# Kernel tuning notes

Hardware: AMD Instinct MI355X
Metric: run time of the kernel (lower is better)

The kernel has to match this reference:

```python
"""One inference step of a 1-layer hybrid streaming encoder (parallel head groups).

Layer: x += W_out [DiffAttn(h) ; ConformerConv(h)],  h = RMSNorm(x)  (one combined input projection W_in)
       x += relu(RMSNorm(x) W_up)^2 W_down;  final RMSNorm.
Frames are grouped in chunks of CHUNK=64; every mixer is chunk-causal.

Inputs:
  x_prompt   (BATCH, SEQ, D_MODEL)            first SEQ frames of BATCH new streams (positions 0..SEQ-1)
  x_sample   (DEC_BATCH, DEC_SEQ, D_MODEL)    next frames of DEC_BATCH running streams (positions PAST_LEN..)
  cache_k    (DEPTH, DEC_BATCH, PAST_LEN, N_HEADS_A, 2*HEAD_DIM_A)   [k1 | k2] rows of the differential attention
  cache_v    (DEPTH, DEC_BATCH, PAST_LEN, N_HEADS_A, V_DIM_A)
  state_conv (DEPTH, DEC_BATCH, CONV_WIDTH-1, WIDTH_B)               last GLU outputs feeding the depthwise conv
  weights (see setup_inputs)
Returns the tuple
  (y_prompt  (BATCH, SEQ, D_MODEL),
   y_sample  (DEC_BATCH, DEC_SEQ, D_MODEL),
   k_prompt  (DEPTH, BATCH, SEQ, N_HEADS_A, 2*HEAD_DIM_A),
   v_prompt  (DEPTH, BATCH, SEQ, N_HEADS_A, V_DIM_A),
   conv_prompt (DEPTH, BATCH, CONV_WIDTH-1, WIDTH_B),
   k_sample  (DEPTH, DEC_BATCH, DEC_SEQ, N_HEADS_A, 2*HEAD_DIM_A),
   v_sample  (DEPTH, DEC_BATCH, DEC_SEQ, N_HEADS_A, V_DIM_A),
   conv_sample (DEPTH, DEC_BATCH, CONV_WIDTH-1, WIDTH_B))
"""
import math
import jax, jax.numpy as jnp
from jax import lax

D_MODEL = 1024
BATCH = 16
SEQ = 2048
DEPTH = 1
DEC_BATCH = 32
DEC_SEQ = 32
PAST_LEN = 2048

CHUNK = 64
Q_BLOCK = 128
N_HEADS_A = D_MODEL // 256
HEAD_DIM_A = 64
V_DIM_A = 2 * HEAD_DIM_A
QK_WIDTH = N_HEADS_A * 2 * HEAD_DIM_A
WIDTH_A = N_HEADS_A * V_DIM_A
WIDTH_B = D_MODEL - WIDTH_A
A_COLS = 2 * QK_WIDTH + WIDTH_A
IN_COLS = A_COLS + 2 * WIDTH_B
CONV_WIDTH = 31
CONV_PAD = CONV_WIDTH - 1
D_FF = 4 * D_MODEL
N_BUCKETS = 32
MAX_DISTANCE = 128
EPS = 1e-6
NEG_INF = -1e30


def _rms_norm(x, g):
    xf = x.astype(jnp.float32)
    y = xf * lax.rsqrt(jnp.mean(xf * xf, axis=-1, keepdims=True) + EPS)
    return (y * g.astype(jnp.float32)).astype(x.dtype)


def _layer_norm(x, g, b):
    xf = x.astype(jnp.float32)
    mu = jnp.mean(xf, axis=-1, keepdims=True)
    var = jnp.mean(jnp.square(xf - mu), axis=-1, keepdims=True)
    y = (xf - mu) * lax.rsqrt(var + EPS)
    return (y * g.astype(jnp.float32) + b.astype(jnp.float32)).astype(x.dtype)


def _rel_bucket(rel):
    half = N_BUCKETS // 2
    max_exact = half // 2
    n = -rel
    ret = jnp.where(n < 0, half, 0)
    n = jnp.abs(n)
    nf = jnp.maximum(n, 1).astype(jnp.float32)
    large = max_exact + (jnp.log(nf / max_exact) / math.log(MAX_DISTANCE / max_exact)
                         * (half - max_exact)).astype(jnp.int32)
    large = jnp.minimum(large, half - 1)
    return ret + jnp.where(n < max_exact, n, large)


def _diff_attention(q, k, v, past_len, rel_bias, lam, subln_g, lam_init):
    B, T = q.shape[0], q.shape[1]
    n_keys = k.shape[1]
    scale = HEAD_DIM_A ** -0.5
    qh = q.reshape(B, T, N_HEADS_A, 2, HEAD_DIM_A) * scale
    kh = k.reshape(B, n_keys, N_HEADS_A, 2, HEAD_DIM_A)
    outs = []
    for start in range(0, T, Q_BLOCK):
        stop = min(start + Q_BLOCK, T)
        k_end = past_len + stop
        q_pos = past_len + jnp.arange(start, stop)
        k_pos = jnp.arange(k_end)
        bias = rel_bias[_rel_bucket(k_pos[None, :] - q_pos[:, None])]
        bias = jnp.transpose(bias, (2, 0, 1)).astype(jnp.float32)
        mask = (k_pos[None, :] // CHUNK) <= (q_pos[:, None] // CHUNK)
        s = jnp.einsum('bqhmd,bkhmd->bhmqk', qh[:, start:stop], kh[:, :k_end]).astype(jnp.float32)
        s = jnp.where(mask, s + bias[None, :, None], NEG_INF)
        p = jax.nn.softmax(s, axis=-1)
        attn = p[:, :, 0] - lam * p[:, :, 1]
        outs.append(jnp.einsum('bhqk,bkhd->bqhd', attn.astype(v.dtype), v[:, :k_end]))
    o = jnp.concatenate(outs, axis=1)
    o = _rms_norm(o, subln_g) * (1.0 - lam_init)
    return o.reshape(B, T, WIDTH_A)


def _causal_depthwise_conv(u_full, w_dw, b_dw):
    y = lax.conv_general_dilated(u_full, w_dw[:, None, :].astype(u_full.dtype), window_strides=(1,),
                                 padding='VALID', dimension_numbers=('NWC', 'WIO', 'NWC'),
                                 feature_group_count=WIDTH_B)
    return y + b_dw


def _layer(x, past_k, past_v, conv_prefix, rel_bias, lam_init, ln1_g, w_in, lq1, lk1, lq2, lk2,
           subln_g, w_dw, b_dw, cln_g, cln_b, w_out, ln2_g, w_up, w_down):
    B, T, _ = x.shape
    h = _rms_norm(x, ln1_g)
    proj = h @ w_in
    q = proj[..., :QK_WIDTH].reshape(B, T, N_HEADS_A, 2 * HEAD_DIM_A)
    k = proj[..., QK_WIDTH:2 * QK_WIDTH].reshape(B, T, N_HEADS_A, 2 * HEAD_DIM_A)
    v = proj[..., 2 * QK_WIDTH:A_COLS].reshape(B, T, N_HEADS_A, V_DIM_A)
    u = proj[..., A_COLS:A_COLS + WIDTH_B] * jax.nn.sigmoid(proj[..., A_COLS + WIDTH_B:])
    if past_k is None:
        past_len, k_all, v_all = 0, k, v
    else:
        past_len = past_k.shape[1]
        k_all = jnp.concatenate([past_k, k], axis=1)
        v_all = jnp.concatenate([past_v, v], axis=1)
    f32 = jnp.float32
    lam = (jnp.exp(jnp.sum(lq1.astype(f32) * lk1.astype(f32)))
           - jnp.exp(jnp.sum(lq2.astype(f32) * lk2.astype(f32))) + lam_init)
    a = _diff_attention(q, k_all, v_all, past_len, rel_bias, lam, subln_g, lam_init)
    u_full = jnp.concatenate([conv_prefix.astype(u.dtype), u], axis=1)
    c = _layer_norm(_causal_depthwise_conv(u_full, w_dw, b_dw), cln_g, cln_b)
    c = c * jax.nn.sigmoid(c)
    x = x + jnp.concatenate([a, c], axis=-1) @ w_out
    h2 = _rms_norm(x, ln2_g)
    x = x + jnp.square(jax.nn.relu(h2 @ w_up)) @ w_down
    return x, k, v, u_full[:, -CONV_PAD:]


def setup_inputs(seed: int = 0) -> dict:
    key = jax.random.key(seed)
    ks = jax.random.split(key, 24)
    n = jax.random.normal
    f = jnp.float32
    H = N_HEADS_A
    return {
        'x_prompt': n(ks[0], (BATCH, SEQ, D_MODEL), f),
        'x_sample': n(ks[1], (DEC_BATCH, DEC_SEQ, D_MODEL), f),
        'cache_k': n(ks[2], (DEPTH, DEC_BATCH, PAST_LEN, H, 2 * HEAD_DIM_A), f),
        'cache_v': n(ks[3], (DEPTH, DEC_BATCH, PAST_LEN, H, V_DIM_A), f),
        'state_conv': 0.5 * n(ks[4], (DEPTH, DEC_BATCH, CONV_PAD, WIDTH_B), f),
        'rel_bias': 0.5 * n(ks[5], (N_BUCKETS, H), f),
        'ln1_g': 1.0 + 0.05 * n(ks[6], (DEPTH, D_MODEL), f),
        'w_in': n(ks[7], (DEPTH, D_MODEL, IN_COLS), f) * D_MODEL ** -0.5,
        'lambda_q1': 0.1 * n(ks[8], (DEPTH, HEAD_DIM_A), f),
        'lambda_k1': 0.1 * n(ks[9], (DEPTH, HEAD_DIM_A), f),
        'lambda_q2': 0.1 * n(ks[10], (DEPTH, HEAD_DIM_A), f),
        'lambda_k2': 0.1 * n(ks[11], (DEPTH, HEAD_DIM_A), f),
        'subln_g': 1.0 + 0.05 * n(ks[12], (DEPTH, V_DIM_A), f),
        'w_dw': n(ks[13], (DEPTH, CONV_WIDTH, WIDTH_B), f) * CONV_WIDTH ** -0.5,
        'b_dw': 0.02 * n(ks[14], (DEPTH, WIDTH_B), f),
        'conv_ln_g': 1.0 + 0.05 * n(ks[15], (DEPTH, WIDTH_B), f),
        'conv_ln_b': 0.02 * n(ks[16], (DEPTH, WIDTH_B), f),
        'w_out': n(ks[17], (DEPTH, WIDTH_A + WIDTH_B, D_MODEL), f) * (WIDTH_A + WIDTH_B) ** -0.5,
        'ln2_g': 1.0 + 0.05 * n(ks[18], (DEPTH, D_MODEL), f),
        'w_up': n(ks[19], (DEPTH, D_MODEL, D_FF), f) * D_MODEL ** -0.5,
        'w_down': n(ks[20], (DEPTH, D_FF, D_MODEL), f) * D_FF ** -0.5,
        'ln_f_g': 1.0 + 0.05 * n(ks[21], (D_MODEL,), f),
    }


def reference(x_prompt, x_sample, cache_k, cache_v, state_conv, rel_bias, ln1_g, w_in,
              lambda_q1, lambda_k1, lambda_q2, lambda_k2, subln_g, w_dw, b_dw, conv_ln_g,
              conv_ln_b, w_out, ln2_g, w_up, w_down, ln_f_g):
    yp, ys = x_prompt, x_sample
    kp, vp, cp, ksm, vsm, csm = [], [], [], [], [], []
    for l in range(DEPTH):
        lam_init = 0.8 - 0.6 * math.exp(-0.3 * l)
        wts = (ln1_g[l], w_in[l], lambda_q1[l], lambda_k1[l], lambda_q2[l], lambda_k2[l],
               subln_g[l], w_dw[l], b_dw[l], conv_ln_g[l], conv_ln_b[l], w_out[l], ln2_g[l],
               w_up[l], w_down[l])
        zero_prefix = jnp.zeros((yp.shape[0], CONV_PAD, WIDTH_B), yp.dtype)
        yp, k1, v1, c1 = _layer(yp, None, None, zero_prefix, rel_bias, lam_init, *wts)
        ys, k2, v2, c2 = _layer(ys, cache_k[l], cache_v[l], state_conv[l], rel_bias, lam_init, *wts)
        kp.append(k1); vp.append(v1); cp.append(c1)
        ksm.append(k2); vsm.append(v2); csm.append(c2)
    yp = _rms_norm(yp, ln_f_g)
    ys = _rms_norm(ys, ln_f_g)
    return (yp, ys, jnp.stack(kp), jnp.stack(vp), jnp.stack(cp), jnp.stack(ksm), jnp.stack(vsm), jnp.stack(csm))
```

## Files before the change

kernel.hip:

```cpp
#include <hip/hip_runtime.h>
#include <hip/hip_bf16.h>
#include <cstdio>
#include <cstdint>
#include <cmath>
namespace pg8 {
#define PG8_LAS __attribute__((address_space(3)))
typedef unsigned short bf16_t;
typedef short bf16x8 __attribute__((ext_vector_type(8)));
typedef float f32x4 __attribute__((ext_vector_type(4)));
typedef unsigned u32x4 __attribute__((ext_vector_type(4)));
constexpr int BM = 256, BK = 64, HALF = 128, HTB = HALF * BK * 2  , STAGE_BYTES = 8 * HTB, NXCD = 8, WGM = 8;

__host__ __device__ __forceinline__ int lds_byte(int r, int c) { const int st = (r >> 4) * 2 + (c >> 5), rr = r & 15, cc = c & 31, ob = rr * 64 + cc * 2; return st * 1024 + (ob ^ (((ob >> 9) & 1) << 5)); }
__host__ __device__ __forceinline__ void stage_rc(int b, int& R, int& C) { const int st = b / 1024, sb = b % 1024, swz = sb ^ (((sb >> 9) & 1) << 5); R = (st >> 1) * 16 + swz / 64; C = (st & 1) * 32 + (swz % 64) / 2; }
__host__ __device__ __forceinline__ int perm32(int rho) { const int n = rho >> 4, i = rho & 15; return 8 * (i >> 2) + 4 * n + (i & 3); }

struct Unit { int pm, pn; };
struct Gemm { const bf16_t* A; const bf16_t* Bt; int M, N, K; };

struct StaticOrder {
    int nM, nN, nwg, G, c;
    __host__ __device__ void init(int M, int N, int G_, int c_) { nM = M / BM; nN = N / BM; nwg = nM * nN; G = G_; c = c_; }
    __host__ __device__ bool next(int i, Unit& u) const {
        const long L = (long)i * G + c; if (L >= nwg) return false;
        int wgid = (int)L; { const int q = nwg / NXCD, r = nwg % NXCD, xcd = wgid % NXCD, off = wgid / NXCD; wgid = (xcd < r ? xcd * (q + 1) : r * (q + 1) + (xcd - r) * q) + off; }
        const int nig = WGM * nN, gid = wgid / nig, fm = gid * WGM, gsz = (nM - fm) < WGM ? (nM - fm) : WGM;
        u.pm = fm + ((wgid % nig) % gsz); u.pn = (wgid % nig) / gsz; return true;
    }
    __device__ __forceinline__ void a_ready(const Unit&) const {}
    __device__ __forceinline__ void done(const Unit&) const {}
};


__device__ __forceinline__ unsigned cvt_pk_bf16(float lo, float hi) { unsigned r; asm volatile("v_cvt_pk_bf16_f32 %0, %1, %2" : "=v"(r) : "v"(lo), "v"(hi)); return r; }
__device__ __forceinline__ u32x4 pack8(const f32x4 v0, const f32x4 v1) { u32x4 w; w.x = cvt_pk_bf16(v0[0], v0[1]); w.y = cvt_pk_bf16(v0[2], v0[3]); w.z = cvt_pk_bf16(v1[0], v1[1]); w.w = cvt_pk_bf16(v1[2], v1[3]); return w; }
__device__ __forceinline__ float sigmoidf_fast(float g) { return __builtin_amdgcn_rcpf(1.0f + __builtin_amdgcn_exp2f(-1.4426950408889634f * g)); }

constexpr int PROMPT_ROWS = 32768;
constexpr int KC_ROWS = 2112;

struct EpiProj {
    static constexpr bool PERM = true, AFTER_DRAIN = false;
    bf16_t *Q, *Kp, *Vp, *Kc, *Vc, *U; float *okp, *ovp, *oks, *ovs; float qscale;
    __device__ __forceinline__ void operator()(const f32x4 (&acc)[2][2][4][2], const Unit& u, int wr, int wc, int fr, int fq) const {
        const int pn = u.pn; const bool sample = u.pm >= PROMPT_ROWS / BM;
        const int row0 = u.pm * BM + wr * 64 + fr, cl = wc * 32 + 8 * fq;
        if (pn < 2) {
#pragma unroll
            for (int ai = 0; ai < 2; ++ai)
#pragma unroll
                for (int m = 0; m < 4; ++m) { bf16_t* rp = Q + (size_t)(row0 + ai * HALF + m * 16) * 512 + pn * 256 + cl;
#pragma unroll
                    for (int bj = 0; bj < 2; ++bj) *(u32x4*)(rp + bj * HALF) = pack8(acc[ai][bj][m][0] * qscale, acc[ai][bj][m][1] * qscale); }
        } else if (pn < 6) {
            const bool isV = pn >= 4; const int c0 = (pn & 1) * 256 + cl;
#pragma unroll
            for (int ai = 0; ai < 2; ++ai)
#pragma unroll
                for (int m = 0; m < 4; ++m) { const int R = row0 + ai * HALF + m * 16; bf16_t* bp; float* fp;
                    if (!sample) { bp = (isV ? Vp : Kp) + (size_t)R * 512 + c0; fp = (isV ? ovp : okp) + (size_t)R * 512 + c0; }
                    else { const int s = R - PROMPT_ROWS, b = s >> 5, t = s & 31; bp = (isV ? Vc : Kc) + (size_t)(b * KC_ROWS + 2048 + t) * 512 + c0; fp = (isV ? ovs : oks) + (size_t)s * 512 + c0; }
#pragma unroll
                    for (int bj = 0; bj < 2; ++bj) { const f32x4 v0 = acc[ai][bj][m][0], v1 = acc[ai][bj][m][1];
                        *(u32x4*)(bp + bj * HALF) = pack8(v0, v1); *(f32x4*)(fp + bj * HALF) = v0; *(f32x4*)(fp + bj * HALF + 4) = v1; } }
        } else {
            const int c0 = (pn - 6) * 128 + cl;
#pragma unroll
            for (int ai = 0; ai < 2; ++ai)
#pragma unroll
                for (int m = 0; m < 4; ++m) { const int R = row0 + ai * HALF + m * 16; f32x4 o0, o1;
#pragma unroll
                    for (int i = 0; i < 4; ++i) { o0[i] = acc[ai][0][m][0][i] * sigmoidf_fast(acc[ai][1][m][0][i]); o1[i] = acc[ai][0][m][1][i] * sigmoidf_fast(acc[ai][1][m][1][i]); }
                    *(u32x4*)(U + (size_t)R * 512 + c0) = pack8(o0, o1); }
        }
    }
};
struct EpiRes1 {
    static constexpr bool PERM = true, AFTER_DRAIN = false;
    const float* resP; const float* resS; bf16_t* XB; float* ssq;
    __device__ __forceinline__ void operator()(const f32x4 (&acc)[2][2][4][2], const Unit& u, int wr, int wc, int fr, int fq) const {
        const int row0 = u.pm * BM + wr * 64 + fr, col0 = u.pn * BM + wc * 32 + 8 * fq;
        const float* rbase = (u.pm >= PROMPT_ROWS / BM) ? resS - (size_t)PROMPT_ROWS * 1024 : resP;
#pragma unroll
        for (int ai = 0; ai < 2; ++ai)
#pragma unroll
            for (int m = 0; m < 4; ++m) { const int R = row0 + ai * HALF + m * 16; const size_t off = (size_t)R * 1024 + col0; float q = 0.f;
#pragma unroll
                for (int bj = 0; bj < 2; ++bj) { const f32x4 r0 = *(const f32x4*)(rbase + off + bj * HALF), r1 = *(const f32x4*)(rbase + off + bj * HALF + 4);
                    const f32x4 v0 = r0 + acc[ai][bj][m][0], v1 = r1 + acc[ai][bj][m][1];
                    q += (v0[0] * v0[0] + v0[1] * v0[1]) + (v0[2] * v0[2] + v0[3] * v0[3]) + (v1[0] * v1[0] + v1[1] * v1[1]) + (v1[2] * v1[2] + v1[3] * v1[3]);
                    *(u32x4*)(XB + off + bj * HALF) = pack8(v0, v1); }
                q += __shfl_xor(q, 16); q += __shfl_xor(q, 32);
                if (fq == 0) ssq[(size_t)R * 16 + u.pn * 4 + wc] = q; }
    }
};
struct EpiRelu2 {
    static constexpr bool PERM = true, AFTER_DRAIN = false;
    bf16_t* O; int ldc; const float* ssq; float eps;
    __device__ __forceinline__ void operator()(const f32x4 (&acc)[2][2][4][2], const Unit& u, int wr, int wc, int fr, int fq) const {
        const int row0 = u.pm * BM + wr * 64 + fr, col0 = u.pn * BM + wc * 32 + 8 * fq;
#pragma unroll
        for (int ai = 0; ai < 2; ++ai)
#pragma unroll
            for (int m = 0; m < 4; ++m) { const int R = row0 + ai * HALF + m * 16; const f32x4* sp = (const f32x4*)(ssq + (size_t)R * 16);
                const f32x4 s0 = sp[0], s1 = sp[1], s2 = sp[2], s3 = sp[3]; const f32x4 st = (s0 + s1) + (s2 + s3);
                const float rstd = 1.0f / sqrtf(((st[0] + st[1]) + (st[2] + st[3])) * (1.0f / 1024.0f) + eps);
                bf16_t* rp = O + (size_t)R * ldc + col0;
#pragma unroll
                for (int bj = 0; bj < 2; ++bj) { f32x4 v0 = acc[ai][bj][m][0], v1 = acc[ai][bj][m][1];
#pragma unroll
                    for (int i = 0; i < 4; ++i) { const float a = fmaxf(v0[i], 0.f) * rstd, b = fmaxf(v1[i], 0.f) * rstd; v0[i] = a * a; v1[i] = b * b; }
                    *(u32x4*)(rp + bj * HALF) = pack8(v0, v1); } }
    }
};
struct EpiRes2 {
    static constexpr bool PERM = true, AFTER_DRAIN = false;
    const bf16_t* XB; float* out;
// ... 121 lines not shown
#undef PG8_SA
#undef PG8_SB
#undef PG8_STAGE
#undef PG8_LDA
#undef PG8_LDB
#undef PG8_MMA
#undef PG8_WAIT_V
#undef PG8_WAIT_L
#undef PG8_BAR
#undef PG8_SCHED
}
}

constexpr int DM = 1024, NSEQ_P = 16, TP = 2048, NSEQ_S = 32, TS = 32, PAST = 2048;
constexpr int MROWS = NSEQ_P * TP + NSEQ_S * TS;
constexpr int NH = 4, INCOLS = 2560, DFF = 4096, CW = 31, CPAD = 30, WB = 512;
constexpr float EPS = 1e-6f, LAM_INIT = 0.2f;
constexpr float LOG2E = 1.4426950408889634f;
constexpr size_t O_YP = 0, O_YS = (size_t)NSEQ_P * TP * DM, O_KP = O_YS + (size_t)NSEQ_S * TS * DM, O_VP = O_KP + (size_t)NSEQ_P * TP * 512,
                 O_CP = O_VP + (size_t)NSEQ_P * TP * 512, O_KS = O_CP + (size_t)NSEQ_P * CPAD * WB, O_VS = O_KS + (size_t)NSEQ_S * TS * 512,
                 O_CS = O_VS + (size_t)NSEQ_S * TS * 512, O_END = O_CS + (size_t)NSEQ_S * CPAD * WB;
static_assert(O_END == 69943296, "output size");
constexpr size_t MiB = 1u << 20;
constexpr size_t WS_CTL = 0, CTL_ZERO_BYTES = 1 * MiB;
constexpr size_t WS_SSQ = 1 * MiB + 512 * 1024;
constexpr size_t WS_WIN = 4 * MiB, WS_WOUT = 9 * MiB, WS_WUP = 11 * MiB, WS_WDN = 19 * MiB;
constexpr size_t WS_XN = 27 * MiB;
constexpr size_t WS_H = 93 * MiB;
constexpr size_t WS_Q = 93 * MiB, WS_KP = 126 * MiB, WS_VP = 158 * MiB, WS_KC = 190 * MiB, WS_VC = 256 * MiB, WS_U = 322 * MiB, WS_AC = 355 * MiB, WS_END = 421 * MiB;
static_assert(WS_SSQ + (size_t)MROWS * 16 * 4 <= WS_WIN && WS_WDN + (size_t)DM * DFF * 2 <= WS_XN && WS_XN + (size_t)MROWS * DM * 2 <= WS_H && WS_H + (size_t)MROWS * DFF * 2 <= WS_END && WS_KC + (size_t)NSEQ_S * pg8::KC_ROWS * 512 * 2 <= WS_VC && WS_VC + (size_t)NSEQ_S * pg8::KC_ROWS * 512 * 2 <= WS_U && WS_U + (size_t)MROWS * 512 * 2 <= WS_AC && WS_AC + (size_t)MROWS * DM * 2 <= WS_END, "ws map");
constexpr int CW_TMO = 0, CW_CODE = 1, CW_BAR = 4096;

constexpr int RING_OFF = 0, RING_BYTES = 131072;
constexpr int LDSCTL_OFF = RING_BYTES, MISC_OFF = LDSCTL_OFF + 320;
constexpr int LDS_BYTES = 147456;
constexpr int NWAVES = 8;

#define GAS __attribute__((address_space(1)))
#define LAS __attribute__((address_space(3)))
typedef unsigned short bf16;
typedef unsigned v4u __attribute__((ext_vector_type(4)));
typedef float f32x4 __attribute__((ext_vector_type(4)));
typedef float f32x16 __attribute__((ext_vector_type(16)));
typedef short bf16x8 __attribute__((ext_vector_type(8)));
typedef short s16x4 __attribute__((ext_vector_type(4)));
typedef GAS unsigned gu32;
#define RLX_AGENT __ATOMIC_RELAXED, __HIP_MEMORY_SCOPE_AGENT
#define LDS_WAIT() asm volatile("s_waitcnt lgkmcnt(0)" ::: "memory")
#define VM_WAIT() asm volatile("s_waitcnt vmcnt(0)" ::: "memory")
__device__ __forceinline__ unsigned f2bf(float f) { unsigned u = __builtin_bit_cast(unsigned, f); return (u + 0x7fffu + ((u >> 16) & 1u)) >> 16; }
__device__ __forceinline__ unsigned pk2(float lo, float hi) { return f2bf(lo) | (f2bf(hi) << 16); }
__device__ __forceinline__ float bf2f(unsigned short h) { return __builtin_bit_cast(float, (unsigned)h << 16); }

namespace att {
constexpr int SLOTK = 16384, SLOTV = 16384;
constexpr int L_K = 0, L_V = 2 * SLOTK, L_WS = L_V + 2 * SLOTV, L_TAB = L_WS + 2048, L_END = L_TAB + 4 * 192 * 4;
static_assert(L_END <= RING_BYTES, "attention LDS");
__device__ __forceinline__ int crow(int r, int hi) { return (r & 3) + 8 * (r >> 2) + 4 * hi; }
typedef float f32x2_t __attribute__((ext_vector_type(2))); typedef __bf16 bf16x2_t __attribute__((ext_vector_type(2)));
__device__ __forceinline__ unsigned cvtpk_s(float lo, float hi) { f32x2_t v = {lo, hi}; bf16x2_t b = __builtin_convertvector(v, bf16x2_t); return __builtin_bit_cast(unsigned, b); }
typedef short v4i16_t __attribute__((ext_vector_type(4)));
__device__ __forceinline__ s16x4 vtr(const LAS unsigned char* p) { return __builtin_bit_cast(s16x4, __builtin_amdgcn_ds_read_tr16_b64_v4i16((LAS v4i16_t*)p)); }
__device__ __forceinline__ void glds(const bf16* g, LAS unsigned char* l) { __builtin_amdgcn_global_load_lds((const unsigned*)g, (LAS unsigned*)l, 16, 0, 0); }
__device__ __forceinline__ int t5_bucket(int delta) {
    int n = -delta, ret = 0; if (n < 0) { ret = 16; n = -n; }
    const int v = n < 8 ? n : (n < 12 ? 8 : n < 16 ? 9 : n < 23 ? 10 : n < 32 ? 11 : n < 46 ? 12 : n < 64 ? 13 : n < 91 ? 14 : 15);
    return ret + v;
}
struct AUnit { const bf16* Q; const bf16* K; const bf16* V; bf16* O; int h, NT, nkeys, qpos0, nrb; };

__device__ __forceinline__ void attn_unit(const AUnit& u, LAS unsigned char* lds, float lam, const float* __restrict__ subg) {
    const int tid = threadIdx.x, lane = tid & 63, r32 = lane & 31, hi = lane >> 5;
    const int wid = __builtin_amdgcn_readfirstlane(tid >> 6), mp = wid & 1, rb = wid >> 1;
    const bool active = rb < u.nrb;
    const int qbase = u.qpos0 + 32 * rb, chunk = qbase >> 6;
    LAS float* wsf = (LAS float*)(lds + L_WS) + wid * 64;
    const LAS float* tab = (const LAS float*)(lds + L_TAB) + u.h * 192;
    const bf16* ksrc = u.K + (size_t)lane * 512 + u.h * 128 + wid * 8;
    const bf16* vsrc = u.V + (size_t)(16 * (wid & 3) + (lane >> 2)) * 512 + u.h * 128 + (wid >> 2) * 32 + (lane & 3) * 8;
#define ATT_DMA(t, slot) do { const size_t go_ = (size_t)(t) * 64 * 512; \
        glds(ksrc + go_, lds + L_K + (slot) * SLOTK + wid * 1024); glds(ksrc + go_ + 64, lds + L_K + (slot) * SLOTK + 8192 + wid * 1024); \
        glds(vsrc + go_, lds + L_V + (slot) * SLOTV + wid * 1024); glds(vsrc + go_ + 64, lds + L_V + (slot) * SLOTV + 8192 + wid * 1024); } while (0)
    bf16x8 qr[4];
#pragma unroll
    for (int d0 = 0; d0 < 4; ++d0) qr[d0] = active ? *(const bf16x8*)(u.Q + (size_t)(32 * rb + r32) * 512 + u.h * 128 + mp * 64 + d0 * 16 + hi * 8) : (bf16x8){0, 0, 0, 0, 0, 0, 0, 0};
    float m = -1e30f, l = 0.f; f32x16 o[4];
#pragma unroll
    for (int d = 0; d < 4; ++d) o[d] = f32x16{};
    ATT_DMA(0, 0);
    for (int t = 0; t < u.NT; ++t) {
        asm volatile("s_waitcnt vmcnt(0) lgkmcnt(0)\n\ts_barrier" ::: "memory");
        if (t + 1 < u.NT) ATT_DMA(t + 1, (t + 1) & 1);
        if (active && t <= chunk) {
            const int slot = t & 1;
            const LAS unsigned char* kb = lds + L_K + slot * SLOTK + mp * 8192 + hi * 1024 + r32 * 16;
            f32x16 p0 = f32x16{}, p1 = f32x16{};
#pragma unroll
            for (int d0 = 0; d0 < 4; ++d0) { const bf16x8 b0 = *(const LAS bf16x8*)(kb + d0 * 2048), b1 = *(const LAS bf16x8*)(kb + d0 * 2048 + 512);
                p0 = __builtin_amdgcn_mfma_f32_32x32x16_bf16(b0, qr[d0], p0, 0, 0, 0); p1 = __builtin_amdgcn_mfma_f32_32x32x16_bf16(b1, qr[d0], p1, 0, 0, 0); }
            const int kq = 64 * t - qbase;
            if (kq + 63 <= -128) { const float c = tab[0];
#pragma unroll
                for (int r = 0; r < 16; ++r) { p0[r] += c; p1[r] += c; } }
            else { const int dl = kq - r32 + 128;
#pragma unroll
                for (int r = 0; r < 16; ++r) { const int j = dl + crow(r, hi); const int i0 = min(max(j, 0), 191), i1 = min(max(j + 32, 0), 191); p0[r] += tab[i0]; p1[r] += tab[i1]; } }
            if (64 * t + 64 > u.nkeys) {
#pragma unroll
                for (int r = 0; r < 16; ++r) { const int j = 64 * t + crow(r, hi); if (j >= u.nkeys) p0[r] = -1e30f; if (j + 32 >= u.nkeys) p1[r] = -1e30f; } }
            float rm = fmaxf(p0[0], p1[0]);
// ... 10 lines not shown
#pragma unroll
                for (int r = 0; r < 16; ++r) { const float a = wsf[crow(r, hi)];
#pragma unroll
                    for (int d = 0; d < 4; ++d) o[d][r] *= a; }
            }
            v4u pw[4];
#pragma unroll
            for (int i = 0; i < 4; ++i) { pw[0][i] = cvtpk_s(p0[2 * i], p0[2 * i + 1]); pw[1][i] = cvtpk_s(p0[8 + 2 * i], p0[9 + 2 * i]); pw[2][i] = cvtpk_s(p1[2 * i], p1[2 * i + 1]); pw[3][i] = cvtpk_s(p1[8 + 2 * i], p1[9 + 2 * i]); }
            const LAS unsigned char* vp = lds + L_V + slot * SLOTV + ((lane >> 4) & 1) * 32 + (lane & 3) * 8 + (4 * hi + ((lane & 15) >> 2)) * 64;
#pragma unroll
            for (int d = 0; d < 4; ++d)
#pragma unroll
                for (int ks = 0; ks < 4; ++ks) { const s16x4 lo = vtr(vp + d * 4096 + ks * 1024), h4 = vtr(vp + d * 4096 + ks * 1024 + 512);
                    const bf16x8 vf = (bf16x8){lo[0], lo[1], lo[2], lo[3], h4[0], h4[1], h4[2], h4[3]};
                    o[d] = __builtin_amdgcn_mfma_f32_32x32x16_bf16(__builtin_bit_cast(bf16x8, pw[ks]), vf, o[d], 0, 0, 0); }
        }
    }
#undef ATT_DMA
    __syncthreads();
    { auto rr = __builtin_amdgcn_permlane32_swap(__float_as_uint(l), __float_as_uint(l), false, false); l = __uint_as_float(rr[0]) + __uint_as_float(rr[1]); }
    if (active) {
        if (hi == 0) wsf[r32] = 1.0f / l;
#pragma unroll
        for (int r = 0; r < 16; ++r) { const float a = wsf[crow(r, hi)];
#pragma unroll
            for (int d = 0; d < 4; ++d) o[d][r] *= a; }
        if (mp == 1) { LAS float* X = (LAS float*)lds + rb * 4096;
#pragma unroll
            for (int d = 0; d < 4; ++d)
#pragma unroll
                for (int r = 0; r < 16; ++r) X[(d * 16 + r) * 64 + lane] = o[d][r]; }
    }
    __syncthreads();
    if (active && mp == 0) {
        const LAS float* X = (const LAS float*)lds + rb * 4096;
        float ss[16];
#pragma unroll
        for (int r = 0; r < 16; ++r) ss[r] = 0.f;
#pragma unroll
        for (int d = 0; d < 4; ++d)
#pragma unroll
            for (int r = 0; r < 16; ++r) { const float a = o[d][r] - lam * X[(d * 16 + r) * 64 + lane]; o[d][r] = a; ss[r] += a * a; }
#pragma unroll
        for (int off = 1; off < 32; off <<= 1)
#pragma unroll
            for (int r = 0; r < 16; ++r) ss[r] += __shfl_xor(ss[r], off);
        float g[4];
#pragma unroll
        for (int d = 0; d < 4; ++d) g[d] = subg[32 * d + r32] * (1.0f - LAM_INIT);
#pragma unroll
        for (int r = 0; r < 16; ++r) { const float rstd = 1.0f / sqrtf(ss[r] * (1.0f / 128.0f) + EPS); bf16* op = u.O + (size_t)(32 * rb + crow(r, hi)) * 1024 + u.h * 128 + r32;
#pragma unroll
            for (int d = 0; d < 4; ++d) op[32 * d] = (bf16)f2bf(o[d][r] * rstd * g[d]); }
    }
    __syncthreads();
}
}
#define XB_TMO      128
#define XB_XCNT(j)  (256  + 64 * (j))
#define XB_XSUB(j)  (1280 + 64 * (j))
#define XB_XGEN(j)  (2304 + 64 * (j))
#define XB_TOP      3328
#define XB_TOPGEN   3392
#define XCD_BAR_WORDS 3456
#define XB_SPIN_CAP (1u << 18)

__device__ __forceinline__ unsigned xb_ld(unsigned* p)              { return __hip_atomic_load(p, __ATOMIC_RELAXED, __HIP_MEMORY_SCOPE_AGENT); }
__device__ __forceinline__ unsigned xb_add(unsigned* p, unsigned v) { return __hip_atomic_fetch_add(p, v, __ATOMIC_RELAXED, __HIP_MEMORY_SCOPE_AGENT); }
__device__ __forceinline__ unsigned xb_xcc_id() { return (unsigned)__builtin_amdgcn_s_getreg((3 << 11) | 20) & 0xFu; }
#define XB_SPIN(cond, bar) do { unsigned _sp = 0; while (cond) { __builtin_amdgcn_s_sleep(1); \
    if ((++_sp & 255u) == 0u) { if (xb_ld(&(bar)[XB_TMO])) break; if (_sp > XB_SPIN_CAP) { atomicAdd(&(bar)[XB_TMO], 1u); break; } } } } while (0)

struct XcdBarrier {
    unsigned* bar; unsigned x;
    volatile LAS unsigned* st;
};

__device__ __forceinline__ XcdBarrier xcd_barrier_post(unsigned* bar, volatile LAS unsigned* st) {
    XcdBarrier b; b.bar = bar; b.x = xb_xcc_id(); b.st = st;
    if (threadIdx.x == 0) (void)xb_add(&bar[XB_XCNT(b.x)], 1u);
    return b;
}
__device__ __forceinline__ void xcd_barrier_complete(unsigned* bar, unsigned x, unsigned& nloc, unsigned& nx) {
    const unsigned G = gridDim.x * gridDim.y * gridDim.z;
    unsigned sum, cnt, mine, sp = 0u;
    for (;;) {
        sum = 0u; cnt = 0u; mine = 0u;
#pragma unroll
        for (unsigned j = 0; j < 16; ++j) { const unsigned c = xb_ld(&bar[XB_XCNT(j)]); sum += c; cnt += (c > 0u) ? 1u : 0u; mine = (j == x) ? c : mine; }
        if (sum == G) break;
        __builtin_amdgcn_s_sleep(1);
        if ((++sp & 255u) == 0u) { if (xb_ld(&bar[XB_TMO])) break; if (sp > XB_SPIN_CAP) { atomicAdd(&bar[XB_TMO], 1u); break; } }
    }
    nloc = mine > 0u ? mine : 1u; nx = cnt > 0u ? cnt : 1u;
}

__device__ __forceinline__ void xcd_barrier(const XcdBarrier& b) {
    asm volatile("s_waitcnt vmcnt(0)" ::: "memory");
    __syncthreads();
    if (threadIdx.x == 0) {
        unsigned* bar = b.bar;
        __builtin_amdgcn_s_waitcnt(0);
        unsigned nloc = b.st[0], nx = b.st[1];
        if (nloc == 0u) { xcd_barrier_complete(bar, b.x, nloc, nx); b.st[0] = nloc; b.st[1] = nx; }
        const unsigned old = xb_add(&bar[XB_XSUB(b.x)], 1u);
        const unsigned gen = old / nloc;
// ... 23 lines not shown
    int tid, lane, wave;
    int vcu, G;
    const float *xp, *xs, *cache_k, *cache_v, *state_conv, *rel_bias, *ln1_g, *w_in, *lq1, *lk1, *lq2, *lk2, *subln_g, *w_dw, *b_dw, *cln_g, *cln_b, *w_out, *ln2_g, *w_up, *w_down, *lnf_g;
    float* out;
    bf16 *Win_t, *Wout_t, *Wup_t, *Wdn_t, *XN, *Q, *Kp, *Vp, *Kc, *Vc, *U, *AC, *H; float* ssq;
};
__device__ __forceinline__ float wave_sum(float v) {
#pragma unroll
    for (int o = 1; o < 64; o <<= 1) v += __shfl_xor(v, o);
    return v;
}
__device__ __forceinline__ void p0_transpose_item(const float* W, int K, int N, bf16* WT, LAS float* scr, int k0, int n0, int sn0, int lane, const float* kgain = nullptr) {
#pragma unroll 8
    for (int i = 0; i < 32; ++i) { const int kk = 2 * i + (lane >> 5); const float gk = kgain ? kgain[k0 + kk] : 1.0f; scr[kk * 33 + (lane & 31)] = W[(size_t)(k0 + kk) * N + sn0 + (lane & 31)] * gk; }
    LDS_WAIT(); asm volatile("" ::: "memory");
    const int c = lane & 7;
#pragma unroll
    for (int j = 0; j < 4; ++j) { const int n = (lane >> 3) + 8 * j; const LAS float* s = scr + (8 * c) * 33 + n;
        v4u o; o.x = pk2(s[0 * 33], s[1 * 33]); o.y = pk2(s[2 * 33], s[3 * 33]); o.z = pk2(s[4 * 33], s[5 * 33]); o.w = pk2(s[6 * 33], s[7 * 33]);
        *(GAS v4u*)(WT + (size_t)(n0 + n) * K + k0 + 8 * c) = o; }
    LDS_WAIT(); asm volatile("" ::: "memory");
}
__device__ __forceinline__ int win_src_col(int n0) {
    if (n0 < 1536) return n0;
    const int j = n0 - 1536, t = j >> 8, jj = j & 255;
    return jj < 128 ? 1536 + 128 * t + jj : 2048 + 128 * t + (jj - 128);
}
template <bool BF> __device__ __forceinline__ void rms_row(const float* xrow, const float* g, void* orow, int lane) {
    const GAS f32x4* xr = (const GAS f32x4*)xrow + lane; const GAS f32x4* gr = (const GAS f32x4*)g + lane;
    f32x4 v[4]; float s = 0.f;
#pragma unroll
    for (int j = 0; j < 4; ++j) { v[j] = xr[64 * j]; s += (v[j].x * v[j].x + v[j].y * v[j].y) + (v[j].z * v[j].z + v[j].w * v[j].w); }
    const float rstd = 1.0f / sqrtf(wave_sum(s) * (1.0f / 1024.0f) + EPS);
#pragma unroll
    for (int j = 0; j < 4; ++j) { const f32x4 gg = gr[64 * j]; const f32x4 y = v[j] * rstd * gg;
        if (BF) ((GAS unsigned long long*)orow)[lane + 64 * j] = (unsigned long long)pk2(y.x, y.y) | ((unsigned long long)pk2(y.z, y.w) << 32);
        else ((GAS f32x4*)orow)[lane + 64 * j] = y; }
}
__device__ __forceinline__ const float* x_row(const Frame& F, int R) { return R < pg8::PROMPT_ROWS ? F.xp + (size_t)R * DM : F.xs + (size_t)(R - pg8::PROMPT_ROWS) * DM; }

__device__ __forceinline__ void p0_prologue(Frame& F) {
    LAS float* scr = (LAS float*)(F.lds + RING_OFF + F.wave * 16384);
    const int gw = F.vcu * NWAVES + F.wave, NGW = F.G * NWAVES;
    constexpr int I_IN = (DM / 64) * (INCOLS / 32), I_OUT = (DM / 64) * (DM / 32), I_UP = (DM / 64) * (DFF / 32), I_DN = (DFF / 64) * (DM / 32);
    constexpr int NITEMS = I_IN + I_OUT + I_UP + I_DN;
    for (int it = gw; it < NITEMS; it += NGW) {
        int r = it;
        if (r < I_IN) { const int nb = INCOLS / 32, kb = r / nb, n0 = 32 * (r % nb); p0_transpose_item(F.w_in, DM, INCOLS, F.Win_t, scr, 64 * kb, n0, win_src_col(n0), F.lane); continue; } r -= I_IN;
        if (r < I_OUT) { const int nb = DM / 32, kb = r / nb, n0 = 32 * (r % nb); p0_transpose_item(F.w_out, DM, DM, F.Wout_t, scr, 64 * kb, n0, n0, F.lane); continue; } r -= I_OUT;
        if (r < I_UP) { const int nb = DFF / 32, kb = r / nb, n0 = 32 * (r % nb); p0_transpose_item(F.w_up, DM, DFF, F.Wup_t, scr, 64 * kb, n0, n0, F.lane, F.ln2_g); continue; } r -= I_UP;
        { const int nb = DM / 32, kb = r / nb, n0 = 32 * (r % nb); p0_transpose_item(F.w_down, DFF, DM, F.Wdn_t, scr, 64 * kb, n0, n0, F.lane); }
    }
    for (int R = gw; R < MROWS; R += NGW) rms_row<true>(x_row(F, R), F.ln1_g, F.XN + (size_t)R * DM, F.lane);
    const int gt = (F.vcu * NWAVES + F.wave) * 64 + F.lane, NGT = NGW * 64;
    constexpr int GPB = PAST * 512 / 8;
    for (int g = gt; g < NSEQ_S * GPB; g += NGT) { const int b = g / GPB, w = g % GPB; const size_t so = (size_t)g * 8, dof = ((size_t)b * pg8::KC_ROWS * 512) + (size_t)w * 8;
        const f32x4 a0 = *(const GAS f32x4*)(F.cache_k + so), a1 = *(const GAS f32x4*)(F.cache_k + so + 4), b0 = *(const GAS f32x4*)(F.cache_v + so), b1 = *(const GAS f32x4*)(F.cache_v + so + 4);
        v4u ko, vo; ko.x = pk2(a0.x, a0.y); ko.y = pk2(a0.z, a0.w); ko.z = pk2(a1.x, a1.y); ko.w = pk2(a1.z, a1.w); vo.x = pk2(b0.x, b0.y); vo.y = pk2(b0.z, b0.w); vo.z = pk2(b1.x, b1.y); vo.w = pk2(b1.z, b1.w);
        *(GAS v4u*)(F.Kc + dof) = ko; *(GAS v4u*)(F.Vc + dof) = vo; }
    constexpr int ZPB = 32 * 512 / 8;
    for (int g = gt; g < NSEQ_S * ZPB; g += NGT) { const int b = g / ZPB, w = g % ZPB; const size_t dof = ((size_t)b * pg8::KC_ROWS + 2080) * 512 + (size_t)w * 8; const v4u z = {0u, 0u, 0u, 0u};
        *(GAS v4u*)(F.Kc + dof) = z; *(GAS v4u*)(F.Vc + dof) = z; }
}

__device__ __forceinline__ void attn_phase(Frame& F) {
    LAS float* tab = (LAS float*)(F.lds + att::L_TAB);
    for (int i = F.tid; i < 4 * 192; i += NWAVES * 64) { const int h = i / 192, d = i % 192 - 128; tab[i] = F.rel_bias[att::t5_bucket(d) * NH + h] * LOG2E; }
    float s1 = 0.f, s2 = 0.f;
    for (int i = 0; i < 64; ++i) { s1 += F.lq1[i] * F.lk1[i]; s2 += F.lq2[i] * F.lk2[i]; }
    const float lam = expf(s1) - expf(s2) + LAM_INIT;
    __syncthreads();
    for (int pg = F.vcu; pg < 256; pg += F.G) {
        const int bh = pg >> 2, s = pg & 3, b = bh >> 2, h = bh & 3;
        for (int i = 0; i < 4; ++i) { const int qb = (i == 0) ? 15 - s : (i == 1) ? 8 + s : (i == 2) ? 7 - s : s;
            att::AUnit u; u.Q = F.Q + (size_t)(b * TP + 128 * qb) * 512; u.K = F.Kp + (size_t)b * TP * 512; u.V = F.Vp + (size_t)b * TP * 512; u.O = F.AC + (size_t)(b * TP + 128 * qb) * 1024;
            u.h = h; u.NT = 2 * qb + 2; u.nkeys = 64 * u.NT; u.qpos0 = 128 * qb; u.nrb = 4;
            att::attn_unit(u, F.lds, lam, F.subln_g); }
    }
    for (int su = F.vcu; su < NSEQ_S * NH; su += F.G) {
        const int b = su >> 2, h = su & 3;
        att::AUnit u; u.Q = F.Q + (size_t)(pg8::PROMPT_ROWS + b * TS) * 512; u.K = F.Kc + (size_t)b * pg8::KC_ROWS * 512; u.V = F.Vc + (size_t)b * pg8::KC_ROWS * 512; u.O = F.AC + (size_t)(pg8::PROMPT_ROWS + b * TS) * 1024;
        u.h = h; u.NT = 33; u.nkeys = PAST + TS; u.qpos0 = PAST; u.nrb = 1;
        att::attn_unit(u, F.lds, lam, F.subln_g);
    }
}

__device__ __forceinline__ float dpp_row_sum(float v) {
    v += __builtin_bit_cast(float, __builtin_amdgcn_update_dpp(0, __builtin_bit_cast(int, v), 0xB1, 0xF, 0xF, true));
    v += __builtin_bit_cast(float, __builtin_amdgcn_update_dpp(0, __builtin_bit_cast(int, v), 0x4E, 0xF, 0xF, true));
    v += __builtin_bit_cast(float, __builtin_amdgcn_update_dpp(0, __builtin_bit_cast(int, v), 0x141, 0xF, 0xF, true));
    v += __builtin_bit_cast(float, __builtin_amdgcn_update_dpp(0, __builtin_bit_cast(int, v), 0x140, 0xF, 0xF, true));
    return v;
}
__device__ __forceinline__ float dpp_wave_sum63(float v) {
    v = dpp_row_sum(v);
    v += __builtin_bit_cast(float, __builtin_amdgcn_update_dpp(0, __builtin_bit_cast(int, v), 0x142, 0xA, 0xF, false));
    v += __builtin_bit_cast(float, __builtin_amdgcn_update_dpp(0, __builtin_bit_cast(int, v), 0x143, 0xC, 0xF, false));
    return v;
}
template <int NPRE, bool HP> __device__ __forceinline__ void conv_load(float (&u0)[38], float (&u1)[38], const bf16* up, const float* pp) {
#pragma unroll
    for (int i = 0; i < 38; ++i) {
        if (i >= NPRE) { const unsigned v = *(const unsigned*)(up + (size_t)i * WB); u0[i] = __builtin_bit_cast(float, v << 16); u1[i] = __builtin_bit_cast(float, v & 0xffff0000u); }
        else if (HP) { const float2 v = *(const float2*)(pp + (size_t)i * WB); u0[i] = v.x; u1[i] = v.y; }
        else { u0[i] = 0.f; u1[i] = 0.f; } }
}
__device__ __forceinline__ void conv_phase(Frame& F) {
    LAS float* red = (LAS float*)(F.lds + 96 * 1024);
    LAS float* stat = red + 128;
    const int cp = F.tid & 255, rh = F.wave >> 2, c = 2 * cp;
    float w0[CW], w1[CW];
#pragma unroll
    for (int j = 0; j < CW; ++j) { const float2 ww = *(const float2*)(F.w_dw + j * WB + c); w0[j] = ww.x; w1[j] = ww.y; }
    const float2 bdw = *(const float2*)(F.b_dw + c), lg = *(const float2*)(F.cln_g + c), lb = *(const float2*)(F.cln_b + c);
    constexpr int NU_P = NSEQ_P * (TP / 16), NU_S = NSEQ_S * (TS / 16);
    for (int un = F.vcu; un < NU_P + NU_S; un += F.G) {
        int b, t0, T, rowbase; const float* pre = nullptr; float* ost;
        if (un < NU_P) { b = un / (TP / 16); t0 = (un % (TP / 16)) * 16; T = TP; rowbase = b * TP; ost = F.out + O_CP + (size_t)b * CPAD * WB; }
        else { const int s = un - NU_P; b = s >> 1; t0 = (s & 1) * 16; T = TS; rowbase = pg8::PROMPT_ROWS + b * TS; pre = F.state_conv + (size_t)b * CPAD * WB; ost = F.out + O_CS + (size_t)b * CPAD * WB; }
        const int tb = t0 + 8 * rh;
        float u0[38], u1[38];
        { const int npre = tb >= CPAD ? 0 : CPAD - tb;
            const bf16* up = F.U + (size_t)(rowbase + tb - CPAD) * WB + c; const float* pp = pre ? pre + (size_t)tb * WB + c : nullptr;
            if (npre == 0) conv_load<0, false>(u0, u1, up, pp);
            else if (pre) { if (npre == 30) conv_load<30, true>(u0, u1, up, pp); else if (npre == 22) conv_load<22, true>(u0, u1, up, pp); else if (npre == 14) conv_load<14, true>(u0, u1, up, pp); else conv_load<6, true>(u0, u1, up, pp); }
            else { if (npre == 30) conv_load<30, false>(u0, u1, up, pp); else if (npre == 22) conv_load<22, false>(u0, u1, up, pp); else if (npre == 14) conv_load<14, false>(u0, u1, up, pp); else conv_load<6, false>(u0, u1, up, pp); } }
        float y0[8], y1[8];
#pragma unroll
        for (int i = 0; i < 8; ++i) { float a0 = bdw.x, a1 = bdw.y;
#pragma unroll
            for (int j = 0; j < CW; ++j) { a0 += w0[j] * u0[i + j]; a1 += w1[j] * u1[i + j]; }
            y0[i] = a0; y1[i] = a1; }
#pragma unroll
        for (int i = 0; i < 8; ++i) { const float s1 = dpp_wave_sum63(y0[i] + y1[i]), s2 = dpp_wave_sum63(y0[i] * y0[i] + y1[i] * y1[i]);
            if (F.lane == 63) { red[F.wave * 16 + 2 * i] = s1; red[F.wave * 16 + 2 * i + 1] = s2; } }
        __syncthreads();
        if (F.tid < 16) { const int r = F.tid, h = r >> 3, i = r & 7; float a = 0.f, q = 0.f;
#pragma unroll
            for (int ww = 0; ww < 4; ++ww) { a += red[(4 * h + ww) * 16 + 2 * i]; q += red[(4 * h + ww) * 16 + 2 * i + 1]; }
            const float mean = a * (1.0f / WB), var = fmaxf(q * (1.0f / WB) - mean * mean, 0.f);
            stat[2 * r] = mean; stat[2 * r + 1] = 1.0f / sqrtf(var + EPS); }
        __syncthreads();
#pragma unroll
        for (int i = 0; i < 8; ++i) { const float mean = stat[2 * (8 * rh + i)], rstd = stat[2 * (8 * rh + i) + 1];
            float v0 = (y0[i] - mean) * rstd * lg.x + lb.x, v1 = (y1[i] - mean) * rstd * lg.y + lb.y; v0 = v0 * pg8::sigmoidf_fast(v0); v1 = v1 * pg8::sigmoidf_fast(v1);
            *(unsigned*)(F.AC + (size_t)(rowbase + tb + i) * 1024 + 512 + c) = pk2(v0, v1);
            const int t = tb + i; if (t >= T - CPAD) *(float2*)(ost + (size_t)(t - (T - CPAD)) * WB + c) = make_float2(u0[CPAD + i], u1[CPAD + i]); }
        __syncthreads();
    }
}

#ifndef MK_N_LAUNCHES
// ... 91 lines not shown
```

Baseline: 1.388 ms.

## Read fp32 KV cache directly in split-K sample attention, drop bf16 cache copy

Removes the prologue pass that converted the fp32 sample KV cache into a bf16 staging buffer and zero-padded it. Adds a dedicated decode attention routine where four wave pairs each process a quarter of the keys. Each pair loads fp32 K/V from the cache, or from the freshly written fp32 outputs for the new tokens, converts them in registers and double-buffers V in LDS. The partial results are merged with a log-sum-exp combine before the subln norm. This saves a full write-and-read round trip of the cache and raises parallelism for the sample units, at the cost of more LDS use and extra synchronisation.

```diff
diff --git a/kernel.hip b/kernel.hip
--- a/kernel.hip
+++ b/kernel.hip
@@ -57,12 +57,14 @@
 #pragma unroll
             for (int ai = 0; ai < 2; ++ai)
 #pragma unroll
-                for (int m = 0; m < 4; ++m) { const int R = row0 + ai * HALF + m * 16; bf16_t* bp; float* fp;
-                    if (!sample) { bp = (isV ? Vp : Kp) + (size_t)R * 512 + c0; fp = (isV ? ovp : okp) + (size_t)R * 512 + c0; }
-                    else { const int s = R - PROMPT_ROWS, b = s >> 5, t = s & 31; bp = (isV ? Vc : Kc) + (size_t)(b * KC_ROWS + 2048 + t) * 512 + c0; fp = (isV ? ovs : oks) + (size_t)s * 512 + c0; }
-#pragma unroll
-                    for (int bj = 0; bj < 2; ++bj) { const f32x4 v0 = acc[ai][bj][m][0], v1 = acc[ai][bj][m][1];
-                        *(u32x4*)(bp + bj * HALF) = pack8(v0, v1); *(f32x4*)(fp + bj * HALF) = v0; *(f32x4*)(fp + bj * HALF + 4) = v1; } }
+                for (int m = 0; m < 4; ++m) { const int R = row0 + ai * HALF + m * 16;
+                    if (!sample) { bf16_t* bp = (isV ? Vp : Kp) + (size_t)R * 512 + c0; float* fp = (isV ? ovp : okp) + (size_t)R * 512 + c0;
+#pragma unroll
+                        for (int bj = 0; bj < 2; ++bj) { const f32x4 v0 = acc[ai][bj][m][0], v1 = acc[ai][bj][m][1];
+                            *(u32x4*)(bp + bj * HALF) = pack8(v0, v1); *(f32x4*)(fp + bj * HALF) = v0; *(f32x4*)(fp + bj * HALF + 4) = v1; } }
+                    else { float* fp = (isV ? ovs : oks) + (size_t)(R - PROMPT_ROWS) * 512 + c0;
+#pragma unroll
+                        for (int bj = 0; bj < 2; ++bj) { *(f32x4*)(fp + bj * HALF) = acc[ai][bj][m][0]; *(f32x4*)(fp + bj * HALF + 4) = acc[ai][bj][m][1]; } } }
         } else {
             const int c0 = (pn - 6) * 128 + cl;
 #pragma unroll
@@ -290,10 +292,25 @@
 __device__ __forceinline__ unsigned pk2(float lo, float hi) { return f2bf(lo) | (f2bf(hi) << 16); }
 __device__ __forceinline__ float bf2f(unsigned short h) { return __builtin_bit_cast(float, (unsigned)h << 16); }
 
+__device__ __forceinline__ float dpp_row_sum(float v) {
+    v += __builtin_bit_cast(float, __builtin_amdgcn_update_dpp(0, __builtin_bit_cast(int, v), 0xB1, 0xF, 0xF, true));
+    v += __builtin_bit_cast(float, __builtin_amdgcn_update_dpp(0, __builtin_bit_cast(int, v), 0x4E, 0xF, 0xF, true));
+    v += __builtin_bit_cast(float, __builtin_amdgcn_update_dpp(0, __builtin_bit_cast(int, v), 0x141, 0xF, 0xF, true));
+    v += __builtin_bit_cast(float, __builtin_amdgcn_update_dpp(0, __builtin_bit_cast(int, v), 0x140, 0xF, 0xF, true));
+    return v;
+}
+__device__ __forceinline__ float dpp_wave_sum63(float v) {
+    v = dpp_row_sum(v);
+    v += __builtin_bit_cast(float, __builtin_amdgcn_update_dpp(0, __builtin_bit_cast(int, v), 0x142, 0xA, 0xF, false));
+    v += __builtin_bit_cast(float, __builtin_amdgcn_update_dpp(0, __builtin_bit_cast(int, v), 0x143, 0xC, 0xF, false));
+    return v;
+}
+
 namespace att {
 constexpr int SLOTK = 16384, SLOTV = 16384;
-constexpr int L_K = 0, L_V = 2 * SLOTK, L_WS = L_V + 2 * SLOTV, L_TAB = L_WS + 2048, L_END = L_TAB + 4 * 192 * 4;
-static_assert(L_END <= RING_BYTES, "attention LDS");
+constexpr int L_K = 0, L_V = 2 * SLOTK;
+constexpr int L_TAB = RING_BYTES + 1024, L_WS = L_TAB + 4 * 192 * 4, L_ML = L_WS + 2048, L_END = L_ML + 2048;
+static_assert(L_V + 2 * SLOTV <= RING_BYTES && L_END <= LDS_BYTES && L_TAB >= MISC_OFF + 128, "attention LDS");
 __device__ __forceinline__ int crow(int r, int hi) { return (r & 3) + 8 * (r >> 2) + 4 * hi; }
 typedef float f32x2_t __attribute__((ext_vector_type(2))); typedef __bf16 bf16x2_t __attribute__((ext_vector_type(2)));
 __device__ __forceinline__ unsigned cvtpk_s(float lo, float hi) { f32x2_t v = {lo, hi}; bf16x2_t b = __builtin_convertvector(v, bf16x2_t); return __builtin_bit_cast(unsigned, b); }
@@ -410,6 +427,125 @@
         for (int r = 0; r < 16; ++r) { const float rstd = 1.0f / sqrtf(ss[r] * (1.0f / 128.0f) + EPS); bf16* op = u.O + (size_t)(32 * rb + crow(r, hi)) * 1024 + u.h * 128 + r32;
 #pragma unroll
             for (int d = 0; d < 4; ++d) op[32 * d] = (bf16)f2bf(o[d][r] * rstd * g[d]); }
+    }
+    __syncthreads();
+}
+}
+
+namespace atts {
+using att::crow; using att::cvtpk_s; using att::vtr; typedef unsigned u32x2_t __attribute__((ext_vector_type(2)));
+constexpr int NTILE = 65, NIT = 17;
+struct SUnit { const float* Kc; const float* Vc; const float* Kn; const float* Vn; const bf16* Q; bf16* O; int h; };
+__device__ __forceinline__ void sattn_unit(const SUnit& u, LAS unsigned char* lds, float lam, const float* __restrict__ subg) {
+    const int tid = threadIdx.x, lane = tid & 63, r32 = lane & 31, hi = lane >> 5;
+    const int wid = __builtin_amdgcn_readfirstlane(tid >> 6), mp = wid & 1, kvq = wid >> 1;
+    LAS float* wsf = (LAS float*)(lds + att::L_WS) + wid * 64;
+    const LAS float* tab = (const LAS float*)(lds + att::L_TAB) + u.h * 192;
+    LAS unsigned char* vslot = lds + kvq * 16384;
+    bf16x8 qr[4];
+#pragma unroll
+    for (int d0 = 0; d0 < 4; ++d0) qr[d0] = *(const bf16x8*)(u.Q + (size_t)r32 * 512 + u.h * 128 + mp * 64 + d0 * 16 + hi * 8);
+    const int koff = r32 * 512 + u.h * 128 + mp * 64 + 8 * hi;
+    const int voff = (lane >> 4) * 512 + u.h * 128 + 64 * mp + 4 * (lane & 15);
+    const int vwoff = (2 * mp + ((lane & 15) >> 3)) * 2048 + (lane >> 4) * 64 + (lane & 7) * 8;
+    const int vroff = ((lane >> 4) & 1) * 32 + (lane & 3) * 8 + (4 * hi + ((lane & 15) >> 2)) * 64;
+    const int nt = (kvq == 3) ? 17 : 16;
+    f32x4 kf[8], vf[8]; bf16x8 kb[4];
+#define ATS_ROWS(T, KP, VP) const float* KP = ((T) < 64) ? u.Kc + (size_t)(T) * 32 * 512 : u.Kn; const float* VP = ((T) < 64) ? u.Vc + (size_t)(T) * 32 * 512 : u.Vn
+#define ATS_LOAD(T) do { ATS_ROWS(T, kp_, vp_); _Pragma("unroll") for (int d0 = 0; d0 < 4; ++d0) { kf[2 * d0] = *(const f32x4*)(kp_ + koff + 16 * d0); kf[2 * d0 + 1] = *(const f32x4*)(kp_ + koff + 16 * d0 + 4); } \
+        _Pragma("unroll") for (int e = 0; e < 8; ++e) vf[e] = *(const f32x4*)(vp_ + voff + e * 4 * 512); } while (0)
+#define ATS_CVT(slot) do { _Pragma("unroll") for (int d0 = 0; d0 < 4; ++d0) { v4u w; w.x = cvtpk_s(kf[2 * d0][0], kf[2 * d0][1]); w.y = cvtpk_s(kf[2 * d0][2], kf[2 * d0][3]); w.z = cvtpk_s(kf[2 * d0 + 1][0], kf[2 * d0 + 1][1]); w.w = cvtpk_s(kf[2 * d0 + 1][2], kf[2 * d0 + 1][3]); kb[d0] = __builtin_bit_cast(bf16x8, w); } \
+        _Pragma("unroll") for (int e = 0; e < 8; ++e) { u32x2_t w; w.x = cvtpk_s(vf[e][0], vf[e][1]); w.y = cvtpk_s(vf[e][2], vf[e][3]); *(LAS u32x2_t*)(vslot + (slot) * 8192 + vwoff + e * 256) = w; } } while (0)
+    float m = -1e30f, l = 0.f; f32x16 o[4];
+#pragma unroll
+    for (int d = 0; d < 4; ++d) o[d] = f32x16{};
+    ATS_LOAD(16 * kvq); ATS_CVT(0);
+    __syncthreads();
+    for (int i = 0; i < NIT; ++i) {
+        const bool have = i < nt, havenext = i + 1 < nt;
+        if (havenext) ATS_LOAD(16 * kvq + i + 1);
+        if (have) {
+            const int slot = i & 1, k0 = 32 * (16 * kvq + i);
+            f32x16 p = f32x16{};
+#pragma unroll
+            for (int d0 = 0; d0 < 4; ++d0) p = __builtin_amdgcn_mfma_f32_32x32x16_bf16(kb[d0], qr[d0], p, 0, 0, 0);
+            const int kq = k0 - PAST;
+            if (kq + 31 <= -128) { const float c = tab[0];
+#pragma unroll
+                for (int r = 0; r < 16; ++r) p[r] += c; }
+            else { const int dl = kq - r32 + 128;
+#pragma unroll
+                for (int r = 0; r < 16; ++r) { const int j = dl + crow(r, hi); p[r] += tab[min(max(j, 0), 191)]; } }
+            float rm = p[0];
+#pragma unroll
+            for (int r = 1; r < 16; ++r) rm = fmaxf(rm, p[r]);
+            { auto rr = __builtin_amdgcn_permlane32_swap(__float_as_uint(rm), __float_as_uint(rm), false, false); rm = fmaxf(__uint_as_float(rr[0]), __uint_as_float(rr[1])); }
+            const float mn = fmaxf(m, rm), alpha = __builtin_amdgcn_exp2f(m - mn); m = mn;
+            float rs = 0.f;
+#pragma unroll
+            for (int r = 0; r < 16; ++r) { p[r] = __builtin_amdgcn_exp2f(p[r] - mn); rs += p[r]; }
+            l = l * alpha + rs;
+            if (__builtin_amdgcn_ballot_w64(alpha != 1.0f) != 0ull) {
+                if (hi == 0) wsf[r32] = alpha;
+#pragma unroll
+                for (int r = 0; r < 16; ++r) { const float a = wsf[crow(r, hi)];
+#pragma unroll
+                    for (int d = 0; d < 4; ++d) o[d][r] *= a; }
+            }
+            v4u pw[2];
+#pragma unroll
+            for (int q = 0; q < 4; ++q) { pw[0][q] = cvtpk_s(p[2 * q], p[2 * q + 1]); pw[1][q] = cvtpk_s(p[8 + 2 * q], p[9 + 2 * q]); }
+            const LAS unsigned char* vp = vslot + slot * 8192 + vroff;
+#pragma unroll
+            for (int d = 0; d < 4; ++d)
+#pragma unroll
+                for (int ks = 0; ks < 2; ++ks) { const s16x4 lo = vtr(vp + d * 2048 + ks * 1024), h4 = vtr(vp + d * 2048 + ks * 1024 + 512);
+                    const bf16x8 vv = (bf16x8){lo[0], lo[1], lo[2], lo[3], h4[0], h4[1], h4[2], h4[3]};
+                    o[d] = __builtin_amdgcn_mfma_f32_32x32x16_bf16(__builtin_bit_cast(bf16x8, pw[ks]), vv, o[d], 0, 0, 0); }
+        }
+        if (havenext) ATS_CVT((i + 1) & 1);
+        __syncthreads();
+    }
+#undef ATS_ROWS
+#undef ATS_LOAD
+#undef ATS_CVT
+    { auto rr = __builtin_amdgcn_permlane32_swap(__float_as_uint(l), __float_as_uint(l), false, false); l = __uint_as_float(rr[0]) + __uint_as_float(rr[1]); }
+    { LAS float* X = (LAS float*)lds + wid * 4096;
+#pragma unroll
+        for (int d = 0; d < 4; ++d)
+#pragma unroll
+            for (int r = 0; r < 16; ++r) X[(d * 16 + r) * 64 + lane] = o[d][r];
+        LAS float* ML = (LAS float*)(lds + att::L_ML) + wid * 64;
+        if (hi == 0) { ML[2 * r32] = m; ML[2 * r32 + 1] = l; } }
+    __syncthreads();
+    {
+        const int q = 4 * wid + (lane >> 4), g = lane & 15, d0 = 8 * g;
+        const int qhi = (q >> 2) & 1, qr_ = (q & 3) + 4 * (q >> 3);
+        const int eoff = ((d0 >> 5) * 16 + qr_) * 64 + (d0 & 31) + 32 * qhi;
+        float a[2][8];
+#pragma unroll
+        for (int mm = 0; mm < 2; ++mm) {
+            float mw[4], lw[4], M = -1e30f;
+#pragma unroll
+            for (int k = 0; k < 4; ++k) { const LAS float* ML = (const LAS float*)(lds + att::L_ML) + (2 * k + mm) * 64; mw[k] = ML[2 * q]; lw[k] = ML[2 * q + 1]; M = fmaxf(M, mw[k]); }
+            float L = 0.f, sc[4];
+#pragma unroll
+            for (int k = 0; k < 4; ++k) { sc[k] = __builtin_amdgcn_exp2f(mw[k] - M); L += sc[k] * lw[k]; }
+            const float inv = 1.0f / L;
+#pragma unroll
+            for (int j = 0; j < 8; ++j) { float acc = 0.f;
+#pragma unroll
+                for (int k = 0; k < 4; ++k) acc += sc[k] * ((const LAS float*)lds)[(2 * k + mm) * 4096 + eoff + j];
+                a[mm][j] = acc * inv; }
+        }
+        float ss = 0.f, v[8];
+#pragma unroll
+        for (int j = 0; j < 8; ++j) { v[j] = a[0][j] - lam * a[1][j]; ss += v[j] * v[j]; }
+        ss = dpp_row_sum(ss);
+        const float rstd = 1.0f / sqrtf(ss * (1.0f / 128.0f) + EPS) * (1.0f - LAM_INIT);
+        const f32x4 g0 = *(const f32x4*)(subg + d0), g1 = *(const f32x4*)(subg + d0 + 4);
+        v4u w; w.x = cvtpk_s(v[0] * rstd * g0[0], v[1] * rstd * g0[1]); w.y = cvtpk_s(v[2] * rstd * g0[2], v[3] * rstd * g0[3]); w.z = cvtpk_s(v[4] * rstd * g1[0], v[5] * rstd * g1[1]); w.w = cvtpk_s(v[6] * rstd * g1[2], v[7] * rstd * g1[3]);
+        *(v4u*)(u.O + (size_t)q * 1024 + u.h * 128 + d0) = w;
     }
     __syncthreads();
 }
@@ -539,15 +675,6 @@
         { const int nb = DM / 32, kb = r / nb, n0 = 32 * (r % nb); p0_transpose_item(F.w_down, DFF, DM, F.Wdn_t, scr, 64 * kb, n0, n0, F.lane); }
     }
     for (int R = gw; R < MROWS; R += NGW) rms_row<true>(x_row(F, R), F.ln1_g, F.XN + (size_t)R * DM, F.lane);
-    const int gt = (F.vcu * NWAVES + F.wave) * 64 + F.lane, NGT = NGW * 64;
-    constexpr int GPB = PAST * 512 / 8;
-    for (int g = gt; g < NSEQ_S * GPB; g += NGT) { const int b = g / GPB, w = g % GPB; const size_t so = (size_t)g * 8, dof = ((size_t)b * pg8::KC_ROWS * 512) + (size_t)w * 8;
-        const f32x4 a0 = *(const GAS f32x4*)(F.cache_k + so), a1 = *(const GAS f32x4*)(F.cache_k + so + 4), b0 = *(const GAS f32x4*)(F.cache_v + so), b1 = *(const GAS f32x4*)(F.cache_v + so + 4);
-        v4u ko, vo; ko.x = pk2(a0.x, a0.y); ko.y = pk2(a0.z, a0.w); ko.z = pk2(a1.x, a1.y); ko.w = pk2(a1.z, a1.w); vo.x = pk2(b0.x, b0.y); vo.y = pk2(b0.z, b0.w); vo.z = pk2(b1.x, b1.y); vo.w = pk2(b1.z, b1.w);
-        *(GAS v4u*)(F.Kc + dof) = ko; *(GAS v4u*)(F.Vc + dof) = vo; }
-    constexpr int ZPB = 32 * 512 / 8;
-    for (int g = gt; g < NSEQ_S * ZPB; g += NGT) { const int b = g / ZPB, w = g % ZPB; const size_t dof = ((size_t)b * pg8::KC_ROWS + 2080) * 512 + (size_t)w * 8; const v4u z = {0u, 0u, 0u, 0u};
-        *(GAS v4u*)(F.Kc + dof) = z; *(GAS v4u*)(F.Vc + dof) = z; }
 }
 
 __device__ __forceinline__ void attn_phase(Frame& F) {
@@ -566,25 +693,12 @@
     }
     for (int su = F.vcu; su < NSEQ_S * NH; su += F.G) {
         const int b = su >> 2, h = su & 3;
-        att::AUnit u; u.Q = F.Q + (size_t)(pg8::PROMPT_ROWS + b * TS) * 512; u.K = F.Kc + (size_t)b * pg8::KC_ROWS * 512; u.V = F.Vc + (size_t)b * pg8::KC_ROWS * 512; u.O = F.AC + (size_t)(pg8::PROMPT_ROWS + b * TS) * 1024;
-        u.h = h; u.NT = 33; u.nkeys = PAST + TS; u.qpos0 = PAST; u.nrb = 1;
-        att::attn_unit(u, F.lds, lam, F.subln_g);
-    }
-}
-
-__device__ __forceinline__ float dpp_row_sum(float v) {
-    v += __builtin_bit_cast(float, __builtin_amdgcn_update_dpp(0, __builtin_bit_cast(int, v), 0xB1, 0xF, 0xF, true));
-    v += __builtin_bit_cast(float, __builtin_amdgcn_update_dpp(0, __builtin_bit_cast(int, v), 0x4E, 0xF, 0xF, true));
-    v += __builtin_bit_cast(float, __builtin_amdgcn_update_dpp(0, __builtin_bit_cast(int, v), 0x141, 0xF, 0xF, true));
-    v += __builtin_bit_cast(float, __builtin_amdgcn_update_dpp(0, __builtin_bit_cast(int, v), 0x140, 0xF, 0xF, true));
-    return v;
-}
-__device__ __forceinline__ float dpp_wave_sum63(float v) {
-    v = dpp_row_sum(v);
-    v += __builtin_bit_cast(float, __builtin_amdgcn_update_dpp(0, __builtin_bit_cast(int, v), 0x142, 0xA, 0xF, false));
-    v += __builtin_bit_cast(float, __builtin_amdgcn_update_dpp(0, __builtin_bit_cast(int, v), 0x143, 0xC, 0xF, false));
-    return v;
-}
+        atts::SUnit u; u.Kc = F.cache_k + (size_t)b * PAST * 512; u.Vc = F.cache_v + (size_t)b * PAST * 512; u.Kn = F.out + O_KS + (size_t)b * TS * 512; u.Vn = F.out + O_VS + (size_t)b * TS * 512;
+        u.Q = F.Q + (size_t)(pg8::PROMPT_ROWS + b * TS) * 512; u.O = F.AC + (size_t)(pg8::PROMPT_ROWS + b * TS) * 1024; u.h = h;
+        atts::sattn_unit(u, F.lds, lam, F.subln_g);
+    }
+}
+
 template <int NPRE, bool HP> __device__ __forceinline__ void conv_load(float (&u0)[38], float (&u1)[38], const bf16* up, const float* pp) {
 #pragma unroll
     for (int i = 0; i < 38; ++i) {
```

Result: faster. 1.345 ms (-3.1%).
